# Kernel optimization log

Hardware: AMD Instinct MI355X
Metric: run time of the kernel (lower is better)

The kernel has to match this reference:

```python
"""One inference step of a 4-layer hybrid decoder trunk (interleaved token mixers + SwiGLU FFN)
for a prompt group and a sample group that share the same weights.

Layer i uses token mixer (i mod 2): 0 -> chunked causal gMLP spatial gating (chunks of 128,
per-group masked lower-triangular 128x128 position mixing), 1 -> gated DeltaNet (short causal
conv on q/k/v, per-head decay, delta rule, gated RMSNorm output). Every layer: pre-RMSNorm mixer +
residual, then pre-RMSNorm SwiGLU FFN + residual; one final RMSNorm.

Inputs:
  x_prompt     (BATCH, SEQ, D_MODEL)          new sequences, positions 0..SEQ-1
  x_sample     (DEC_BATCH, DEC_SEQ, D_MODEL)  new tokens at positions PAST_LEN..PAST_LEN+DEC_SEQ-1
  state_delta  (N_DELTA_LAYERS, DEC_BATCH, H_B, DK, DV)        gated-delta recurrent matrices
  state_conv   (N_DELTA_LAYERS, DEC_BATCH, CONV_W-1, QKV_DIM)  last pre-conv q/k/v rows
  followed by the weights.
Returns the tuple:
  y_prompt            (BATCH, SEQ, D_MODEL)
  y_sample            (DEC_BATCH, DEC_SEQ, D_MODEL)
  new_delta_prompt    (N_DELTA_LAYERS, BATCH, H_B, DK, DV)
  new_conv_prompt     (N_DELTA_LAYERS, BATCH, CONV_W-1, QKV_DIM)
  new_delta_sample    (N_DELTA_LAYERS, DEC_BATCH, H_B, DK, DV)
  new_conv_sample     (N_DELTA_LAYERS, DEC_BATCH, CONV_W-1, QKV_DIM)
  new_chunk_v_sample  (N_CHUNK_LAYERS, DEC_BATCH, DEC_SEQ, D_A)   normalised v rows opening a new chunk
"""
import math
import jax, jax.numpy as jnp
from jax import lax

D_MODEL = 1024
BATCH = 8
SEQ = 2048
DEPTH = 4
DEC_BATCH = 128
DEC_SEQ = 1

N_MIXERS = 2
N_CHUNK_LAYERS = (DEPTH + N_MIXERS - 1) // N_MIXERS
N_DELTA_LAYERS = DEPTH // N_MIXERS
CHUNK = 128
D_A = 2 * D_MODEL
H_A = 8
HD_A = D_A // H_A
H_B = 8
DK = 128
DV = 128
KEY_DIM = H_B * DK
VAL_DIM = H_B * DV
QKV_DIM = 2 * KEY_DIM + VAL_DIM
B_IN_DIM = QKV_DIM + VAL_DIM + 2 * H_B
CONV_W = 4
DELTA_CHUNK = 64
D_FF = ((8 * D_MODEL + 3 * 256 - 1) // (3 * 256)) * 256
EPS = 1e-6


def rmsnorm(x, g):
    xf = x.astype(jnp.float32)
    xf = xf * lax.rsqrt(jnp.mean(xf * xf, axis=-1, keepdims=True) + EPS)
    return (xf * g.astype(jnp.float32)).astype(x.dtype)


def l2norm(x):
    xf = x.astype(jnp.float32)
    return xf * lax.rsqrt(jnp.sum(xf * xf, axis=-1, keepdims=True) + EPS)


def swiglu_ffn(h, w_in, w_out):
    gate, up = jnp.split(h @ w_in, 2, axis=-1)
    return (jax.nn.silu(gate) * up) @ w_out


def chunk_spatial_mix(v, w_s, b_s):
    B, T, _ = v.shape
    nc = -(-T // CHUNK)
    pad = nc * CHUNK - T
    vp = jnp.pad(v, ((0, 0), (0, pad), (0, 0))).reshape(B, nc, CHUNK, H_A, HD_A)
    causal = jnp.tril(jnp.ones((CHUNK, CHUNK), dtype=bool))
    w = jnp.where(causal, w_s, jnp.zeros_like(w_s))
    out = jnp.einsum('gts,bcsgd->bctgd', w, vp) + b_s.T[None, None, :, :, None]
    return out.reshape(B, nc * CHUNK, D_A)[:, :T]


def chunk_mlp_mixer(h, w_in, g_v, w_s, b_s, w_out):
    u, v = jnp.split(jax.nn.gelu(h @ w_in), 2, axis=-1)
    v = rmsnorm(v, g_v)
    return (u * chunk_spatial_mix(v, w_s, b_s)) @ w_out, v


def short_conv(buf, x_new, w):
    full = jnp.concatenate([buf.astype(x_new.dtype), x_new], axis=1)
    T = x_new.shape[1]
    y = full[:, 0:T] * w[0]
    for j in range(1, CONV_W):
        y = y + full[:, j:j + T] * w[j]
    return jax.nn.silu(y), full[:, -(CONV_W - 1):]


def delta_recurrent(q, k, v, g, beta, s0):
    def step(S, inp):
        q_t, k_t, v_t, g_t, b_t = inp
        S = S * jnp.exp(g_t)[..., None, None]
        pred = jnp.einsum('bhkv,bhk->bhv', S, k_t)
        S = S + jnp.einsum('bhk,bhv->bhkv', k_t, b_t[..., None] * (v_t - pred))
        return S, jnp.einsum('bhkv,bhk->bhv', S, q_t)
    xs = (jnp.moveaxis(q, 1, 0), jnp.moveaxis(k, 1, 0), jnp.moveaxis(v, 1, 0),
          jnp.moveaxis(g, 1, 0), jnp.moveaxis(beta, 1, 0))
    S, o = lax.scan(step, s0, xs)
    return jnp.moveaxis(o, 0, 1), S


def delta_chunked(q, k, v, g, beta, s0):
    B, T, H, _ = q.shape
    C = DELTA_CHUNK
    nc = T // C

    def blk(a):
        a = a.reshape(B, nc, C, H, *a.shape[3:])
        return jnp.moveaxis(jnp.moveaxis(a, 1, 0), 2, 3)

    q, k, v, g, beta = blk(q), blk(k), blk(v), blk(g), blk(beta)
    gc = jnp.cumsum(g, axis=-1)
    idx = jnp.arange(C)
    incl = idx[:, None] >= idx[None, :]
    strict = idx[:, None] > idx[None, :]
    diff = gc[..., :, None] - gc[..., None, :]
    decay = jnp.where(incl, jnp.exp(jnp.where(incl, diff, 0.0)), 0.0)
    kb = k * beta[..., None]
    L = jnp.where(strict, jnp.einsum('...id,...jd->...ij', kb, k) * decay, 0.0)
    eye = jnp.eye(C, dtype=jnp.float32)
    Tm = lax.linalg.triangular_solve(eye + L, jnp.broadcast_to(eye, L.shape),
                                     left_side=True, lower=True)
    u = Tm @ (v * beta[..., None])
    w = Tm @ (kb * jnp.exp(gc)[..., None])
    A = jnp.einsum('...id,...jd->...ij', q, k) * decay

    def step(S, inp):
        q_c, k_c, u_c, w_c, gc_c, A_c = inp
        v_new = u_c - jnp.einsum('bhck,bhkv->bhcv', w_c, S)
        o = (jnp.einsum('bhck,bhkv->bhcv', q_c * jnp.exp(gc_c)[..., None], S)
             + jnp.einsum('bhij,bhjv->bhiv', A_c, v_new))
        g_last = gc_c[..., -1:]
        S = (S * jnp.exp(g_last)[..., None]
             + jnp.einsum('bhck,bhcv->bhkv', k_c * jnp.exp(g_last - gc_c)[..., None], v_new))
        return S, o

    S, o = lax.scan(step, s0, (q, k, u, w, gc, A))
    o = jnp.moveaxis(jnp.moveaxis(o, 3, 2), 0, 1).reshape(B, T, H, -1)
    return o, S


def delta_mixer(h, conv_buf, s0, w_in, w_conv, a_log, dt_bias, g_o, w_out, chunked):
    B, T, _ = h.shape
    proj = h @ w_in
    qkv_raw, gate, ba = jnp.split(proj, [QKV_DIM, QKV_DIM + VAL_DIM], axis=-1)
    qkv, new_buf = short_conv(conv_buf, qkv_raw, w_conv)
    q, k, v = jnp.split(qkv, [KEY_DIM, 2 * KEY_DIM], axis=-1)
    q = l2norm(q.reshape(B, T, H_B, DK)) * (DK ** -0.5)
    k = l2norm(k.reshape(B, T, H_B, DK))
    v = v.reshape(B, T, H_B, DV).astype(jnp.float32)
    b_raw, a_raw = jnp.split(ba.astype(jnp.float32), 2, axis=-1)
    beta = jax.nn.sigmoid(b_raw)
    g = -jnp.exp(a_log.astype(jnp.float32)) * jax.nn.softplus(a_raw + dt_bias.astype(jnp.float32))
    if chunked:
        o, s_new = delta_chunked(q, k, v, g, beta, s0.astype(jnp.float32))
    else:
        o, s_new = delta_recurrent(q, k, v, g, beta, s0.astype(jnp.float32))
    o = rmsnorm(o, g_o) * jax.nn.silu(gate.reshape(B, T, H_B, DV).astype(jnp.float32))
    return o.reshape(B, T, VAL_DIM).astype(h.dtype) @ w_out, new_buf, s_new


def run_trunk(x, conv_in, delta_in, p, chunked):
    v_rows, conv_out, delta_out = [], [], []
    for i in range(DEPTH):
        h = rmsnorm(x, p['norm_mix'][i])
        j = i // N_MIXERS
        if i % N_MIXERS == 0:
            y, v = chunk_mlp_mixer(h, p['a_w_in'][j], p['a_v_norm'][j], p['a_w_spatial'][j],
                                   p['a_b_spatial'][j], p['a_w_out'][j])
            v_rows.append(v)
        else:
            y, cb, s = delta_mixer(h, conv_in[j], delta_in[j], p['b_w_in'][j], p['b_w_conv'][j],
                                   p['b_a_log'][j], p['b_dt_bias'][j], p['b_o_norm'][j],
                                   p['b_w_out'][j], chunked)
            conv_out.append(cb)
            delta_out.append(s)
        x = x + y
        x = x + swiglu_ffn(rmsnorm(x, p['norm_ffn'][i]), p['ffn_w_in'][i], p['ffn_w_out'][i])
    return rmsnorm(x, p['norm_final']), v_rows, conv_out, delta_out


def setup_inputs(seed: int = 0) -> dict:
    key = jax.random.key(seed)
    ks = jax.random.split(key, 24)
    f32 = jnp.float32
    NA, NB = N_CHUNK_LAYERS, N_DELTA_LAYERS

    def nrm(k, shape, scale):
        return jax.random.normal(k, shape, f32) * scale

    def gain(k, shape):
        return 1.0 + 0.05 * jax.random.normal(k, shape, f32)

    dt = jnp.exp(jax.random.uniform(ks[16], (NB, H_B), f32, math.log(1e-3), math.log(1e-1)))
    return {
        'x_prompt': nrm(ks[0], (BATCH, SEQ, D_MODEL), 1.0),
        'x_sample': nrm(ks[1], (DEC_BATCH, DEC_SEQ, D_MODEL), 1.0),
        'state_delta': nrm(ks[2], (NB, DEC_BATCH, H_B, DK, DV), 0.1),
        'state_conv': nrm(ks[3], (NB, DEC_BATCH, CONV_W - 1, QKV_DIM), 1.0),
        'norm_mix': gain(ks[4], (DEPTH, D_MODEL)),
        'norm_ffn': gain(ks[5], (DEPTH, D_MODEL)),
        'norm_final': gain(ks[6], (D_MODEL,)),
        'a_w_in': nrm(ks[7], (NA, D_MODEL, 2 * D_A), D_MODEL ** -0.5),
        'a_v_norm': gain(ks[8], (NA, D_A)),
        'a_w_spatial': nrm(ks[9], (NA, H_A, CHUNK, CHUNK), 0.5 * CHUNK ** -0.5),
        'a_b_spatial': 1.0 + 0.1 * jax.random.normal(ks[10], (NA, H_A, CHUNK), f32),
        'a_w_out': nrm(ks[11], (NA, D_A, D_MODEL), 0.5 * D_A ** -0.5),
        'b_w_in': nrm(ks[12], (NB, D_MODEL, B_IN_DIM), D_MODEL ** -0.5),
        'b_w_conv': nrm(ks[13], (NB, CONV_W, QKV_DIM), CONV_W ** -0.5),
        'b_a_log': jnp.log(jax.random.uniform(ks[14], (NB, H_B), f32, 1.0, 16.0)),
        'b_dt_bias': dt + jnp.log(-jnp.expm1(-dt)),
        'b_o_norm': gain(ks[15], (NB, DV)),
        'b_w_out': nrm(ks[17], (NB, VAL_DIM, D_MODEL), 0.5 * VAL_DIM ** -0.5),
        'ffn_w_in': nrm(ks[18], (DEPTH, D_MODEL, 2 * D_FF), D_MODEL ** -0.5),
        'ffn_w_out': nrm(ks[19], (DEPTH, D_FF, D_MODEL), 0.5 * D_FF ** -0.5),
    }


def reference(x_prompt, x_sample, state_delta, state_conv, norm_mix, norm_ffn, norm_final,
              a_w_in, a_v_norm, a_w_spatial, a_b_spatial, a_w_out,
              b_w_in, b_w_conv, b_a_log, b_dt_bias, b_o_norm, b_w_out,
              ffn_w_in, ffn_w_out):
    p = {'norm_mix': norm_mix, 'norm_ffn': norm_ffn, 'norm_final': norm_final,
         'a_w_in': a_w_in, 'a_v_norm': a_v_norm, 'a_w_spatial': a_w_spatial,
         'a_b_spatial': a_b_spatial, 'a_w_out': a_w_out,
         'b_w_in': b_w_in, 'b_w_conv': b_w_conv, 'b_a_log': b_a_log, 'b_dt_bias': b_dt_bias,
         'b_o_norm': b_o_norm, 'b_w_out': b_w_out,
         'ffn_w_in': ffn_w_in, 'ffn_w_out': ffn_w_out}
    conv0 = jnp.zeros((N_DELTA_LAYERS, BATCH, CONV_W - 1, QKV_DIM), x_prompt.dtype)
    delta0 = jnp.zeros((N_DELTA_LAYERS, BATCH, H_B, DK, DV), jnp.float32)
    y_prompt, _, conv_p, delta_p = run_trunk(x_prompt, conv0, delta0, p, True)
    y_sample, v_s, conv_s, delta_s = run_trunk(x_sample, state_conv, state_delta, p, False)
    new_delta_prompt = jnp.stack(delta_p)
    new_conv_prompt = jnp.stack(conv_p)
    new_delta_sample = jnp.stack(delta_s)
    new_conv_sample = jnp.stack(conv_s)
    new_chunk_v_sample = jnp.stack(v_s)
    return (y_prompt, y_sample, new_delta_prompt, new_conv_prompt,
            new_delta_sample, new_conv_sample, new_chunk_v_sample)
```

## Files before the change

kernel.hip:

```cpp
#include <hip/hip_runtime.h>
#include <hip/hip_cooperative_groups.h>
#include <cstdio>
#include <cstdint>
namespace cg = cooperative_groups;

#ifndef MULTI_LAUNCH
#define MULTI_LAUNCH 0
#endif

#define LAS __attribute__((address_space(3)))
typedef unsigned short bf16_t;
typedef short bf16x8 __attribute__((ext_vector_type(8)));
typedef float f32x4 __attribute__((ext_vector_type(4)));
typedef float f32x2 __attribute__((ext_vector_type(2)));
typedef unsigned u32x4 __attribute__((ext_vector_type(4)));
typedef unsigned u32x2 __attribute__((ext_vector_type(2)));

constexpr int D = 1024, MP = 16384, MS = 128, MT = MP + MS;
constexpr int DA = 2048, DFF = 2816, NFIN = 5632, QKV = 3072, BIN = 4112;
constexpr float EPS = 1e-6f;
constexpr int NPHASE = 28;

constexpr size_t al(size_t x) { return (x + 255) & ~(size_t)255; }
constexpr size_t W_AIN = 0;
// ... 333 lines not shown
                    ss[bj] += ((x0[0] * x0[0] + x0[1] * x0[1]) + (x0[2] * x0[2] + x0[3] * x0[3])) + ((x1[0] * x1[0] + x1[1] * x1[1]) + (x1[2] * x1[2] + x1[3] * x1[3])); }
                ss[0] += __shfl_xor(ss[0], 16); ss[1] += __shfl_xor(ss[1], 16); ss[0] += __shfl_xor(ss[0], 32); ss[1] += __shfl_xor(ss[1], 32);
                if (fq == 0) *(f32x2*)(ssq_out + (size_t)row * 32 + (u.pn * 4 + wc) * 2) = ss; }
            asm volatile("" ::: "memory"); }
    }
    __device__ __forceinline__ int brow(int tau, int n) const { return 32 * tau + 16 * n; }
    __device__ __forceinline__ void sk(int row, int tau, int fq, const f32x4 v0, const f32x4 v1) const {
        float ss = 0.f;
#pragma unroll
        for (int n = 0; n < 2; ++n) {
            const int c = 32 * tau + 16 * n + 4 * fq; const size_t o = (size_t)row * D + c;
            const u32x2 xo = *(const u32x2*)(xb + o);
            const f32x4 x = (f32x4){bf_lo(xo.x), bf_hi(xo.x), bf_lo(xo.y), bf_hi(xo.y)} + (n ? v1 : v0);
            u32x2 w; w.x = pk_bf16(x[0], x[1]); w.y = pk_bf16(x[2], x[3]); *(u32x2*)(xb + o) = w;
            ss += (x[0] * x[0] + x[1] * x[1]) + (x[2] * x[2] + x[3] * x[3]); }
        ss += __shfl_xor(ss, 16); ss += __shfl_xor(ss, 32);
        if (fq == 0) ssq_out[(size_t)row * 32 + tau] = ss;
    }
};

template <class Epi>
__device__ __forceinline__ void skinny_gemm(unsigned char* shm, const bf16_t* Xs, const bf16_t* Bt, int K, int ntiles, const Epi& E, int first, int stride) {
    const int tid = opaque_tid(), w = tid >> 6, lane = tid & 63, fr = lane & 15, fq = lane >> 4;
    const int kper = K >> 3, kbeg = w * kper;
    f32x4* red = (f32x4*)shm;
    for (int tau = first; tau < ntiles; tau += stride) {
        f32x4 acc[8][2];
#pragma unroll
        for (int m = 0; m < 8; ++m) { acc[m][0] = (f32x4){0.f, 0.f, 0.f, 0.f}; acc[m][1] = (f32x4){0.f, 0.f, 0.f, 0.f}; }
        const bf16_t* bp0 = Bt + (size_t)(E.brow(tau, 0) + fr) * K + kbeg + 8 * fq;
        const bf16_t* bp1 = Bt + (size_t)(E.brow(tau, 1) + fr) * K + kbeg + 8 * fq;
        const bf16_t* ap = Xs + (size_t)fr * K + kbeg + 8 * fq;
        for (int k = 0; k < kper; k += 32) {
            const bf16x8 b0 = *(const bf16x8*)(bp0 + k), b1 = *(const bf16x8*)(bp1 + k);
            bf16x8 a[8];
#pragma unroll
            for (int m = 0; m < 8; ++m) a[m] = *(const bf16x8*)(ap + (size_t)m * 16 * K + k);
#pragma unroll
            for (int m = 0; m < 8; ++m) { acc[m][0] = __builtin_amdgcn_mfma_f32_16x16x32_bf16(b0, a[m], acc[m][0], 0, 0, 0); acc[m][1] = __builtin_amdgcn_mfma_f32_16x16x32_bf16(b1, a[m], acc[m][1], 0, 0, 0); }
        }
#pragma unroll
        for (int m = 0; m < 8; ++m) { red[(w * 16 + m * 2 + 0) * 64 + lane] = acc[m][0]; red[(w * 16 + m * 2 + 1) * 64 + lane] = acc[m][1]; }
        __syncthreads();
        f32x4 v0 = (f32x4){0.f, 0.f, 0.f, 0.f}, v1 = v0;
#pragma unroll
        for (int w2 = 0; w2 < 8; ++w2) { v0 += red[(w2 * 16 + w * 2 + 0) * 64 + lane]; v1 += red[(w2 * 16 + w * 2 + 1) * 64 + lane]; }
        __syncthreads();
        E.sk(MP + 16 * w + fr, tau, fq, v0, v1);
    }
}

__device__ __forceinline__ void transpose_tile(const float* W, int ldw, int k0, int nsrc0, const float* gain, bf16_t* dst, int K, int ndst0, bf16_t* scr, int lane) {
#pragma unroll 4
    for (int i = 0; i < 16; ++i) {
        const int k = 4 * i + (lane >> 4), n4 = (lane & 15) * 4;
        const f32x4 v = *(const f32x4*)(W + (size_t)(k0 + k) * ldw + nsrc0 + n4);
        const float gk = gain ? gain[k0 + k] : 1.f;
        const unsigned p0 = pk_bf16(v[0] * gk, v[1] * gk), p1 = pk_bf16(v[2] * gk, v[3] * gk);
        scr[(n4 + 0) * 72 + k] = (bf16_t)(p0 & 0xffffu); scr[(n4 + 1) * 72 + k] = (bf16_t)(p0 >> 16);
        scr[(n4 + 2) * 72 + k] = (bf16_t)(p1 & 0xffffu); scr[(n4 + 3) * 72 + k] = (bf16_t)(p1 >> 16);
    }
    asm volatile("s_waitcnt lgkmcnt(0)" ::: "memory");
#pragma unroll
    for (int j = 0; j < 8; ++j) { const int n = (lane >> 3) + 8 * j, c = lane & 7;
        const u32x4 o = *(const u32x4*)(scr + n * 72 + 8 * c); *(u32x4*)(dst + (size_t)(ndst0 + n) * K + k0 + 8 * c) = o; }
    asm volatile("s_waitcnt lgkmcnt(0)" ::: "memory");
}
__device__ __forceinline__ void phase_pre(const Params& p, unsigned char* shm) {
    const int tid = opaque_tid(), w = tid >> 6, lane = tid & 63;
    const int gw = blockIdx.x * 8 + w, NGW = gridDim.x * 8, gt = blockIdx.x * 512 + tid, NGT = gridDim.x * 512;
    unsigned char* ws = p.ws;
    float* ssq = (float*)(ws + A_SSQ);
    bf16_t* xb = (bf16_t*)(ws + A_XB);
    for (int row = gw; row < MT; row += NGW) {
        const float* src = row < MP ? p.in[0] + (size_t)row * D : p.in[1] + (size_t)(row - MP) * D;
        float ss = 0.f;
#pragma unroll
        for (int j = 0; j < 4; ++j) { const f32x4 v = *(const f32x4*)(src + 4 * lane + 256 * j); ss += (v[0] * v[0] + v[1] * v[1]) + (v[2] * v[2] + v[3] * v[3]);
            u32x2 o; o.x = pk_bf16(v[0], v[1]); o.y = pk_bf16(v[2], v[3]); *(u32x2*)(xb + (size_t)row * D + 4 * lane + 256 * j) = o; }
        ss = wave_sum(ss);
        if (lane < 32) ssq[(size_t)row * 32 + lane] = lane == 0 ? ss : 0.f;
    }
    bf16_t* wba = (bf16_t*)(ws + W_BA);
    if (gt < 2 * 16 * 1024) { const int i = gt;     const int j = i >> 14, n = (i >> 10) & 15, k = i & 1023;
        const float v = p.in[12][((size_t)j * 1024 + k) * BIN + 4096 + n] * p.in[4][(2 * j + 1) * 1024 + k];
        wba[i] = (bf16_t)(pk_bf16(v, 0.f) & 0xffffu); }
    bf16_t* scr = (bf16_t*)(shm + w * 9216);
    for (int it = gw; it < 14080; it += NGW) {
        int r = it;
        if (r < 2048) { const int j = r >> 10; r &= 1023; const int kt = r >> 6, nt = r & 63;
            transpose_tile(p.in[7] + (size_t)j * 1024 * 4096, 4096, kt * 64, nt * 64, p.in[4] + (2 * j) * 1024, (bf16_t*)(ws + W_AIN) + (size_t)j * 4096 * 1024, 1024, nt * 64, scr, lane); continue; }
        r -= 2048;
        if (r < 1024) { const int j = r >> 9; r &= 511; const int kt = r >> 4, nt = r & 15;
            transpose_tile(p.in[11] + (size_t)j * 2048 * 1024, 1024, kt * 64, nt * 64, nullptr, (bf16_t*)(ws + W_AOUT) + (size_t)j * 1024 * 2048, 2048, nt * 64, scr, lane); continue; }
        r -= 1024;
        if (r < 2048) { const int j = r >> 10; r &= 1023; const int kt = r >> 6, nt = r & 63;
            transpose_tile(p.in[12] + (size_t)j * 1024 * BIN, BIN, kt * 64, nt * 64, p.in[4] + (2 * j + 1) * 1024, (bf16_t*)(ws + W_BIN) + (size_t)j * 4096 * 1024, 1024, nt * 64, scr, lane); continue; }
        r -= 2048;
        if (r < 512) { const int j = r >> 8; r &= 255; const int kt = r >> 4, nt = r & 15;
            transpose_tile(p.in[17] + (size_t)j * 1024 * 1024, 1024, kt * 64, nt * 64, nullptr, (bf16_t*)(ws + W_BOUT) + (size_t)j * 1024 * 1024, 1024, nt * 64, scr, lane); continue; }
        r -= 512;
        if (r < 5632) { const int l = r / 1408; r -= l * 1408; const int kt = r / 88, nt = r - kt * 88; const int nd = nt * 64, pn = nd >> 8, hh = (nd >> 7) & 1, ii = nd & 127;
            transpose_tile(p.in[18] + (size_t)l * 1024 * NFIN, NFIN, kt * 64, hh * DFF + 128 * pn + ii, p.in[5] + l * 1024, (bf16_t*)(ws + W_FIN) + (size_t)l * NFIN * 1024, 1024, nd, scr, lane); continue; }
        r -= 5632;
        { const int l = r / 704; r -= l * 704; const int kt = r >> 4, nt = r & 15;
            transpose_tile(p.in[19] + (size_t)l * DFF * 1024, 1024, kt * 64, nt * 64, nullptr, (bf16_t*)(ws + W_FOUT) + (size_t)l * 1024 * DFF, DFF, nt * 64, scr, lane); }
    }
}

__device__ __forceinline__ void phase_mix(const Params& p, int j, unsigned char* shm) {
    const int tid = opaque_tid(), w = tid >> 6, lane = tid & 63, fr = lane & 15, fq = lane >> 4;
    unsigned char* ws = p.ws;
    const bf16_t* VT = (const bf16_t*)(ws + R_VT); const bf16_t* U = (const bf16_t*)(ws + R_U); bf16_t* P = (bf16_t*)(ws + R_P);
    const float* Wsp = p.in[9] + (size_t)j * 8 * 128 * 128; const float* bsp = p.in[10] + j * 8 * 128; const float* gv = p.in[8] + j * DA;
    float* sred = (float*)shm; float* rvs = (float*)(shm + 16384); bf16_t* Wl = (bf16_t*)(shm + 16384 + 512);
    for (int task = blockIdx.x; task < 256; task += gridDim.x) {
        const int c = task >> 1, hg = task & 1;
        if (tid < 128) { const f32x4* q = (const f32x4*)((const float*)(ws + A_VSQ) + ((size_t)c * 128 + tid) * 32); f32x4 a = q[0];
#pragma unroll
            for (int i = 1; i < 8; ++i) a += q[i];
            rvs[tid] = rsqrtf(((a[0] + a[1]) + (a[2] + a[3])) * (1.f / 2048.f) + EPS); }
        __syncthreads();
        for (int gi = 0; gi < 4; ++gi) {
            const int g = hg * 4 + gi;
            {   const int t = tid >> 2, s0 = (tid & 3) * 32; const float* wrow = Wsp + (size_t)(g * 128 + t) * 128 + s0;
#pragma unroll
                for (int q = 0; q < 8; ++q) { const int s = s0 + 4 * q; f32x4 v = *(const f32x4*)(wrow + 4 * q); const f32x4 r4 = *(const f32x4*)(rvs + s); v = v * r4;
                    v[0] = (s + 0 <= t) ? v[0] : 0.f; v[1] = (s + 1 <= t) ? v[1] : 0.f; v[2] = (s + 2 <= t) ? v[2] : 0.f; v[3] = (s + 3 <= t) ? v[3] : 0.f;
                    u32x2 o; o.x = pk_bf16(v[0], v[1]); o.y = pk_bf16(v[2], v[3]); *(u32x2*)(Wl + t * 136 + s) = o; } }
            __syncthreads();
            f32x4 acc[8][2];
#pragma unroll
            for (int m = 0; m < 8; ++m) { acc[m][0] = (f32x4){0.f, 0.f, 0.f, 0.f}; acc[m][1] = (f32x4){0.f, 0.f, 0.f, 0.f}; }
            const bf16_t* bp = VT + (size_t)(g * 256 + 32 * w + 8 * (fr >> 2) + (fr & 3)) * MP + c * 128 + 8 * fq;
#pragma unroll
            for (int ks = 0; ks < 4; ++ks) {
                const bf16x8 b0 = *(const bf16x8*)(bp + 32 * ks), b1 = *(const bf16x8*)(bp + (size_t)4 * MP + 32 * ks);
#pragma unroll
                for (int m = 0; m < 8; ++m) if (32 * ks <= 16 * m + 15) {
                    const bf16x8 a = *(const bf16x8*)(Wl + (16 * m + fr) * 136 + 32 * ks + 8 * fq);
                    acc[m][0] = __builtin_amdgcn_mfma_f32_16x16x32_bf16(b0, a, acc[m][0], 0, 0, 0); acc[m][1] = __builtin_amdgcn_mfma_f32_16x16x32_bf16(b1, a, acc[m][1], 0, 0, 0); }
            }
#pragma unroll
            for (int m = 0; m < 8; ++m) { const int t = 16 * m + fr; const float bias = bsp[g * 128 + t]; const size_t row = (size_t)c * 128 + t;
                const int col = g * 256 + 32 * w + 8 * fq; const f32x4 ga = *(const f32x4*)(gv + col), gb = *(const f32x4*)(gv + col + 4);
                const u32x4 uu = *(const u32x4*)(U + row * DA + col); const f32x4 m0 = ga * acc[m][0] + bias, m1 = gb * acc[m][1] + bias;
                u32x4 o; o.x = pk_bf16(bf_lo(uu.x) * m0[0], bf_hi(uu.x) * m0[1]); o.y = pk_bf16(bf_lo(uu.y) * m0[2], bf_hi(uu.y) * m0[3]);
                o.z = pk_bf16(bf_lo(uu.z) * m1[0], bf_hi(uu.z) * m1[1]); o.w = pk_bf16(bf_lo(uu.w) * m1[2], bf_hi(uu.w) * m1[3]);
                *(u32x4*)(P + row * DA + col) = o; }
            __syncthreads();
        }
    }
    const int gw = blockIdx.x * 8 + w;
    if (gw < MS) {
        const int b = gw; const float* vs = (const float*)(ws + A_VS) + (size_t)b * DA; float* vout = p.out + O_CV + ((size_t)j * MS + b) * DA;
        f32x4 v[8]; float ss = 0.f;
#pragma unroll
        for (int i = 0; i < 8; ++i) { v[i] = *(const f32x4*)(vs + i * 256 + lane * 4); ss += (v[i][0] * v[i][0] + v[i][1] * v[i][1]) + (v[i][2] * v[i][2] + v[i][3] * v[i][3]); }
        ss = wave_sum(ss); const float rv = rsqrtf(ss * (1.f / 2048.f) + EPS);
#pragma unroll
        for (int i = 0; i < 8; ++i) { const int col = i * 256 + lane * 4; const f32x4 vn = v[i] * rv * *(const f32x4*)(gv + col);
            *(f32x4*)(vout + col) = vn;
            const float w00 = Wsp[(size_t)i * 128 * 128], b0 = bsp[i * 128];
            const f32x4 mx = vn * w00 + b0; const size_t o = (size_t)(MP + b) * DA + col; const u32x2 uu = *(const u32x2*)(U + o);
            u32x2 r; r.x = pk_bf16(bf_lo(uu.x) * mx[0], bf_hi(uu.x) * mx[1]); r.y = pk_bf16(bf_lo(uu.y) * mx[2], bf_hi(uu.y) * mx[3]); *(u32x2*)(P + o) = r; }
    }
}
// ... 43 lines not shown
                float y[8];
#pragma unroll
                for (int e = 0; e < 4; ++e) { y[e] = a0[e] * wa[0][e] + a1[e] * wa[1][e] + a2[e] * wa[2][e] + a3[e] * wa[3][e]; y[4 + e] = a0[4 + e] * wb[0][e] + a1[4 + e] * wb[1][e] + a2[4 + e] * wb[2][e] + a3[4 + e] * wb[3][e]; }
                float ss = 0.f;
#pragma unroll
                for (int e = 0; e < 8; ++e) { y[e] = silu_f(y[e]); ss += y[e] * y[e]; }
                float sc = 1.f;
                if (i < 4) { ss = sum16(ss); sc = rsqrtf(ss + EPS); if (i < 2) sc *= 0.08838834764831845f; }
                u32x4 o; o.x = pk_bf16(y[0] * sc, y[1] * sc); o.y = pk_bf16(y[2] * sc, y[3] * sc); o.z = pk_bf16(y[4] * sc, y[5] * sc); o.w = pk_bf16(y[6] * sc, y[7] * sc);
                bf16_t* dst = (i < 2 ? QN : (i < 4 ? KN : VV)) + (size_t)row * D + (c0 & 1023);
                *(u32x4*)dst = o;
                win[0] = win[1]; win[1] = win[2]; win[2] = cur[r];
            }
        }
        {   const int row = row0 + (lane >> 3), hh = lane & 7;
            const float braw = ba[(size_t)row * 16 + hh], araw = ba[(size_t)row * 16 + 8 + hh];
            const float beta = 1.f / (1.f + expf(-braw));
            const float xs = araw + p.in[15][lj * 8 + hh]; const float sp = xs > 20.f ? xs : log1pf(expf(xs));
            const float gg = -expf(p.in[14][lj * 8 + hh]) * sp;
            be[(size_t)row * 16 + hh] = beta; be[(size_t)row * 16 + 8 + hh] = gg; }
    }
    for (int sb = w * (int)gridDim.x + (int)blockIdx.x; sb < MS; sb += NGW) {
        const int b = sb, row = MP + sb;
#pragma unroll 1
        for (int i = 0; i < 6; ++i) {
            const int c0 = i * 512 + lane * 8;
            float raw[4][8];
            unpack8(*(const u32x4*)(PROJ + (size_t)row * 4096 + c0), raw[3]);
#pragma unroll
            for (int jj = 0; jj < 3; ++jj) { const float* sp_ = sconv + ((size_t)b * 3 + jj) * QKV + c0; const f32x4 a = *(const f32x4*)sp_, c = *(const f32x4*)(sp_ + 4);
                raw[jj][0] = a[0]; raw[jj][1] = a[1]; raw[jj][2] = a[2]; raw[jj][3] = a[3]; raw[jj][4] = c[0]; raw[jj][5] = c[1]; raw[jj][6] = c[2]; raw[jj][7] = c[3]; }
            float* oc = p.out + O_CS + ((size_t)lj * MS + b) * 3 * QKV + c0;
#pragma unroll
            for (int jj = 0; jj < 3; ++jj) { const int sj = jj + 1;
                *(f32x4*)(oc + (size_t)jj * QKV) = (f32x4){raw[sj][0], raw[sj][1], raw[sj][2], raw[sj][3]}; *(f32x4*)(oc + (size_t)jj * QKV + 4) = (f32x4){raw[sj][4], raw[sj][5], raw[sj][6], raw[sj][7]}; }
            float y[8];
#pragma unroll
            for (int e = 0; e < 8; ++e) y[e] = 0.f;
#pragma unroll
            for (int jj = 0; jj < 4; ++jj) { const f32x4 wa = *(const f32x4*)(wconv + (size_t)jj * QKV + c0), wb = *(const f32x4*)(wconv + (size_t)jj * QKV + c0 + 4);
                y[0] += raw[jj][0] * wa[0]; y[1] += raw[jj][1] * wa[1]; y[2] += raw[jj][2] * wa[2]; y[3] += raw[jj][3] * wa[3];
                y[4] += raw[jj][4] * wb[0]; y[5] += raw[jj][5] * wb[1]; y[6] += raw[jj][6] * wb[2]; y[7] += raw[jj][7] * wb[3]; }
            float ss = 0.f;
#pragma unroll
            for (int e = 0; e < 8; ++e) { y[e] = silu_f(y[e]); ss += y[e] * y[e]; }
            float sc = 1.f;
            if (i < 4) { ss = sum16(ss); sc = rsqrtf(ss + EPS); if (i < 2) sc *= 0.08838834764831845f; }
            u32x4 o; o.x = pk_bf16(y[0] * sc, y[1] * sc); o.y = pk_bf16(y[2] * sc, y[3] * sc); o.z = pk_bf16(y[4] * sc, y[5] * sc); o.w = pk_bf16(y[6] * sc, y[7] * sc);
            bf16_t* dst = (i < 2 ? QN : (i < 4 ? KN : VV)) + (size_t)row * D + (c0 & 1023);
            *(u32x4*)dst = o;
        }
        if (lane < 8) {
            const float braw = ba[(size_t)row * 16 + lane], araw = ba[(size_t)row * 16 + 8 + lane];
            const float beta = 1.f / (1.f + expf(-braw));
            const float xs = araw + p.in[15][lj * 8 + lane]; const float sp = xs > 20.f ? xs : log1pf(expf(xs));
            const float gg = -expf(p.in[14][lj * 8 + lane]) * sp;
            be[(size_t)row * 16 + lane] = beta; be[(size_t)row * 16 + 8 + lane] = gg;
        }
    }
}

__device__ __forceinline__ void phase_prep(const Params& p, int lj, unsigned char* shm) {
    const int tid = opaque_tid(), w = tid >> 6, lane = tid & 63, fr = lane & 15, fq = lane >> 4;
    const int grp = w >> 2, wl = w & 3, gtid = tid & 255;
    unsigned char* ws = p.ws; bf16_t* QN = (bf16_t*)(ws + R_QN); bf16_t* KN = (bf16_t*)(ws + R_KN); bf16_t* VV = (bf16_t*)(ws + R_VV); bf16_t* PROJ = (bf16_t*)(ws + R_PROJ);
    const float* BE = (const float*)(ws + A_BE); float* EGL = (float*)(ws + A_BA);
    float* Lf = (float*)(shm + grp * 18432); float* gcs = Lf + 64 * 68; float* bts = gcs + 64;
    for (int it = 0; it < 4; ++it) {
        const int task = blockIdx.x * 8 + it * 2 + grp;
        if (task >= 2048) break;
        const int b = task >> 8, h = (task >> 5) & 7, n = task & 31; const size_t r0 = (size_t)b * 2048 + n * 64;
        if (wl == 0) {
            float g = BE[(r0 + lane) * 16 + 8 + h]; const float bt = BE[(r0 + lane) * 16 + h];
#pragma unroll
            for (int o = 1; o < 64; o <<= 1) { const float t = __shfl_up(g, o); if (lane >= o) g += t; }
            gcs[lane] = g; bts[lane] = bt; if (lane == 63) EGL[task] = expf(g);
        }
        __syncthreads();
        {
            const int ib = wl; bf16x8 kf[4], qf[4];
#pragma unroll
            for (int ks = 0; ks < 4; ++ks) { kf[ks] = *(const bf16x8*)(KN + (r0 + 16 * ib + fr) * D + h * 128 + 32 * ks + 8 * fq); qf[ks] = *(const bf16x8*)(QN + (r0 + 16 * ib + fr) * D + h * 128 + 32 * ks + 8 * fq); }
            const int i = 16 * ib + fr; const float gi = gcs[i], bi = bts[i];
            for (int jb = 0; jb < 4; ++jb) {
                bf16_t* adst = PROJ + (r0 + i) * 4096 + h * 128 + 16 * jb + 4 * fq;
                if (jb > ib) { *(u32x2*)adst = (u32x2){0u, 0u}; continue; }
                f32x4 aK = (f32x4){0.f, 0.f, 0.f, 0.f}, aQ = aK;
#pragma unroll
                for (int ks = 0; ks < 4; ++ks) { const bf16x8 bfr = *(const bf16x8*)(KN + (r0 + 16 * jb + fr) * D + h * 128 + 32 * ks + 8 * fq);
                    aK = __builtin_amdgcn_mfma_f32_16x16x32_bf16(bfr, kf[ks], aK, 0, 0, 0); aQ = __builtin_amdgcn_mfma_f32_16x16x32_bf16(bfr, qf[ks], aQ, 0, 0, 0); }
                f32x4 Lv, Av;
#pragma unroll
                for (int r = 0; r < 4; ++r) { const int j = 16 * jb + 4 * fq + r; const float e = (i >= j) ? __expf(gi - gcs[j]) : 0.f; Lv[r] = (i > j) ? bi * aK[r] * e : 0.f; Av[r] = aQ[r] * e; }
                *(f32x4*)(Lf + i * 68 + 16 * jb + 4 * fq) = Lv;
                u32x2 o; o.x = pk_bf16(Av[0], Av[1]); o.y = pk_bf16(Av[2], Av[3]); *(u32x2*)adst = o;
            }
        }
        u32x4 qreg[4];
        { const int row = gtid >> 2, seg = gtid & 3;
#pragma unroll
          for (int e = 0; e < 4; ++e) qreg[e] = *(const u32x4*)(QN + (r0 + row) * D + h * 128 + seg * 32 + 8 * e); }
        float x[64];
        { const bf16_t* src = (wl < 2 ? VV : KN) + r0 * D + h * 128 + (wl & 1) * 64 + lane;
#pragma unroll
          for (int i = 0; i < 64; ++i) x[i] = __uint_as_float((unsigned)src[(size_t)i * D] << 16); }
        asm volatile("s_waitcnt vmcnt(0)" ::: "memory");
        __syncthreads();
        { const int row = gtid >> 2, seg = gtid & 3; const float e = __expf(gcs[row]);
#pragma unroll
          for (int q = 0; q < 4; ++q) { u32x4 o; o.x = pk_bf16(bf_lo(qreg[q].x) * e, bf_hi(qreg[q].x) * e); o.y = pk_bf16(bf_lo(qreg[q].y) * e, bf_hi(qreg[q].y) * e); o.z = pk_bf16(bf_lo(qreg[q].z) * e, bf_hi(qreg[q].z) * e); o.w = pk_bf16(bf_lo(qreg[q].w) * e, bf_hi(qreg[q].w) * e);
              *(u32x4*)(QN + (r0 + row) * D + h * 128 + seg * 32 + 8 * q) = o; } }
        const int col = (wl & 1) * 64 + lane;
        if (wl >= 2) {
            const float gl = gcs[63];
            bf16_t* kd = PROJ + (r0 + (col >> 1)) * 4096 + 1024 + h * 128 + (col & 1) * 64;
#pragma unroll
            for (int c8 = 0; c8 < 8; ++c8) { float t[8];
#pragma unroll
                for (int e = 0; e < 8; ++e) t[e] = x[c8 * 8 + e] * __expf(gl - gcs[c8 * 8 + e]);
                u32x4 o; o.x = pk_bf16(t[0], t[1]); o.y = pk_bf16(t[2], t[3]); o.z = pk_bf16(t[4], t[5]); o.w = pk_bf16(t[6], t[7]); *(u32x4*)(kd + c8 * 8) = o; }
#pragma unroll
            for (int i = 0; i < 64; ++i) x[i] *= bts[i] * __expf(gcs[i]);
        } else {
#pragma unroll
            for (int i = 0; i < 64; ++i) x[i] *= bts[i];
        }
#pragma unroll
        for (int i = 1; i < 64; ++i) {
            float a0 = x[i], a1 = 0.f, a2 = 0.f, a3 = 0.f;
#pragma unroll
            for (int j4 = 0; j4 < i; j4 += 4) { const f32x4 l4 = *(const f32x4*)(Lf + i * 68 + j4);
                a0 -= l4[0] * x[j4]; if (j4 + 1 < i) a1 -= l4[1] * x[j4 + 1]; if (j4 + 2 < i) a2 -= l4[2] * x[j4 + 2]; if (j4 + 3 < i) a3 -= l4[3] * x[j4 + 3]; }
            x[i] = (a0 + a1) + (a2 + a3);
        }
        if (wl < 2) {
            bf16_t* ut = VV + (r0 + (col >> 1)) * D + h * 128 + (col & 1) * 64;
#pragma unroll
            for (int c8 = 0; c8 < 8; ++c8) { u32x4 o; o.x = pk_bf16(x[c8 * 8 + 0], x[c8 * 8 + 1]); o.y = pk_bf16(x[c8 * 8 + 2], x[c8 * 8 + 3]); o.z = pk_bf16(x[c8 * 8 + 4], x[c8 * 8 + 5]); o.w = pk_bf16(x[c8 * 8 + 6], x[c8 * 8 + 7]); *(u32x4*)(ut + c8 * 8) = o; }
        } else {
            bf16_t* wd = KN + r0 * D + h * 128 + col;
#pragma unroll
            for (int i = 0; i < 64; ++i) wd[(size_t)i * D] = (bf16_t)(pk_bf16(x[i], 0.f) & 0xffffu);
        }
        __syncthreads();
    }
}

__device__ __forceinline__ void phase_scan(const Params& p, int lj, unsigned char* shm) {
    const int tid = opaque_tid(), w = tid >> 6, lane = tid & 63, fr = lane & 15, fq = lane >> 4, cb = w & 3, db = w >> 2;
    unsigned char* ws = p.ws; const bf16_t* QN = (const bf16_t*)(ws + R_QN); const bf16_t* KN = (const bf16_t*)(ws + R_KN); const bf16_t* VV = (const bf16_t*)(ws + R_VV); const bf16_t* PROJ = (const bf16_t*)(ws + R_PROJ);
    const float* EGL = (const float*)(ws + A_BA); bf16_t* OB = (bf16_t*)(ws + R_OB);
    bf16_t* ST = (bf16_t*)shm; bf16_t* VN = (bf16_t*)(shm + 8704);
    for (int task = blockIdx.x; task < 256; task += gridDim.x) {
        const int b = task & 7, h = task >> 5, vq = (task >> 3) & 3;
        f32x4 Sacc[2]; Sacc[0] = (f32x4){0.f, 0.f, 0.f, 0.f}; Sacc[1] = Sacc[0];
        for (int i = tid; i < 8704 / 4; i += 512) ((unsigned*)ST)[i] = 0u;
        __syncthreads();
        const int dvg = vq * 32 + 16 * db + fr, dkr = 16 * w + fr;
#define SCAN_BAR() do { asm volatile("s_waitcnt lgkmcnt(0)" ::: "memory"); __builtin_amdgcn_s_barrier(); asm volatile("" ::: "memory"); } while (0)
        const unsigned offRow = (unsigned)((16 * cb + fr) * D + 8 * fq), offA = (unsigned)((16 * cb + fr) * 4096 + 8 * fq), offKd = (unsigned)((dkr >> 1) * 4096 + 1024 + (dkr & 1) * 64 + 8 * fq), offUt = (unsigned)((dvg >> 1) * D + (dvg & 1) * 64 + 16 * cb + 4 * fq);
        const bf16_t* const bK = KN + (size_t)b * 2048 * D + h * 128; const bf16_t* const bQ = QN + (size_t)b * 2048 * D + h * 128; const bf16_t* const bV = VV + (size_t)b * 2048 * D + h * 128;
        const bf16_t* const bP = PROJ + (size_t)b * 2048 * 4096 + h * 128;
        bf16_t* const bO = OB + (size_t)b * 2048 * D + h * 128 + vq * 32; const unsigned offO = (unsigned)((16 * cb + fr) * D + 16 * db + 4 * fq);
#define SCAN_LOADC(N_, wf_, ut_) do { const int nn_ = (N_) < 32 ? (N_) : 31; \
            _Pragma("unroll") for (int ks = 0; ks < 4; ++ks) wf_[ks] = *(const bf16x8*)(bK + (size_t)nn_ * 64 * D + offRow + 32 * ks); \
            ut_ = *(const u32x2*)(bV + (size_t)nn_ * 64 * D + offUt); } while (0)
#define SCAN_LOADN(N_, qf_, af_, kdf_) do { const int nn_ = (N_) < 32 ? (N_) : 31; \
            _Pragma("unroll") for (int ks = 0; ks < 2; ++ks) kdf_[ks] = *(const bf16x8*)(bP + (size_t)nn_ * 64 * 4096 + offKd + 32 * ks); \
            _Pragma("unroll") for (int ks = 0; ks < 4; ++ks) qf_[ks] = *(const bf16x8*)(bQ + (size_t)nn_ * 64 * D + offRow + 32 * ks); \
            _Pragma("unroll") for (int ks = 0; ks < 2; ++ks) af_[ks] = *(const bf16x8*)(bP + (size_t)nn_ * 64 * 4096 + offA + 32 * ks); } while (0)
#define SCAN_STEP(N_, wf, utw, qf, af, kdf, nqf, naf, nkdf) do { const int n_ = (N_); \
            SCAN_LOADN(n_ + 1, nqf, naf, nkdf); \
            const float egs_ = EGL[(b * 8 + h) * 32 + n_]; \
            bf16x8 sf[4]; \
            _Pragma("unroll") for (int ks = 0; ks < 4; ++ks) sf[ks] = *(const bf16x8*)(ST + (16 * db + fr) * 136 + 32 * ks + 8 * fq); \
            f32x4 acc = (f32x4){0.f, 0.f, 0.f, 0.f}, oacc = acc; \
            _Pragma("unroll") for (int ks = 0; ks < 4; ++ks) acc = __builtin_amdgcn_mfma_f32_16x16x32_bf16(wf[ks], sf[ks], acc, 0, 0, 0); \
            { u32x2 o; o.x = pk_bf16(bf_lo(utw.x) - acc[0], bf_hi(utw.x) - acc[1]); o.y = pk_bf16(bf_lo(utw.y) - acc[2], bf_hi(utw.y) - acc[3]); *(u32x2*)(VN + (16 * db + fr) * 72 + 16 * cb + 4 * fq) = o; } \
            SCAN_LOADC(n_ + 2, wf, utw); \
            SCAN_BAR(); \
            _Pragma("unroll") for (int dvb = 0; dvb < 2; ++dvb) { Sacc[dvb] = Sacc[dvb] * egs_; \
                _Pragma("unroll") for (int ks = 0; ks < 2; ++ks) { const bf16x8 vnd = *(const bf16x8*)(VN + (16 * dvb + fr) * 72 + 32 * ks + 8 * fq); Sacc[dvb] = __builtin_amdgcn_mfma_f32_16x16x32_bf16(kdf[ks], vnd, Sacc[dvb], 0, 0, 0); } \
                u32x2 o; o.x = pk_bf16(Sacc[dvb][0], Sacc[dvb][1]); o.y = pk_bf16(Sacc[dvb][2], Sacc[dvb][3]); *(u32x2*)(ST + (16 * dvb + fr) * 136 + 16 * w + 4 * fq) = o; } \
            _Pragma("unroll") for (int ks = 0; ks < 4; ++ks) oacc = __builtin_amdgcn_mfma_f32_16x16x32_bf16(sf[ks], qf[ks], oacc, 0, 0, 0); \
            _Pragma("unroll") for (int ks = 0; ks < 2; ++ks) { const bf16x8 vnf = *(const bf16x8*)(VN + (16 * db + fr) * 72 + 32 * ks + 8 * fq); oacc = __builtin_amdgcn_mfma_f32_16x16x32_bf16(vnf, af[ks], oacc, 0, 0, 0); } \
            { u32x2 o; o.x = pk_bf16(oacc[0], oacc[1]); o.y = pk_bf16(oacc[2], oacc[3]); *(u32x2*)(bO + (size_t)n_ * 64 * D + offO) = o; } \
            SCAN_BAR(); } while (0)
        bf16x8 wf0[4], wf1[4], qfa[4], afa[2], kda[2], qfb[4], afb[2], kdb[2]; u32x2 ut0, ut1;
        SCAN_LOADC(0, wf0, ut0); SCAN_LOADN(0, qfa, afa, kda); SCAN_LOADC(1, wf1, ut1);
#pragma unroll 1
        for (int n = 0; n < 32; n += 2) {
            SCAN_STEP(n,     wf0, ut0, qfa, afa, kda, qfb, afb, kdb);
            SCAN_STEP(n + 1, wf1, ut1, qfb, afb, kdb, qfa, afa, kda);
        }
#undef SCAN_STEP
#undef SCAN_LOADC
#undef SCAN_LOADN
#undef SCAN_BAR
        float* So = p.out + O_DP + (((size_t)lj * 8 + b) * 8 + h) * 16384;
#pragma unroll
        for (int dvb = 0; dvb < 2; ++dvb)
#pragma unroll
            for (int r = 0; r < 4; ++r) So[(size_t)(16 * w + 4 * fq + r) * 128 + vq * 32 + 16 * dvb + fr] = Sacc[dvb][r];
        __syncthreads();
    }
}

__device__ __forceinline__ void phase_onorm(const Params& p, int lj, unsigned char* shm) {
    const int tid = opaque_tid(), w = tid >> 6, lane = tid & 63;
    const int gw = blockIdx.x * 8 + w, NGW = gridDim.x * 8;
    unsigned char* ws = p.ws; const bf16_t* OB = (const bf16_t*)(ws + R_OB); const bf16_t* PROJ = (const bf16_t*)(ws + R_PROJ); bf16_t* OG = (bf16_t*)(ws + R_OG);
    const bf16_t* QN = (const bf16_t*)(ws + R_QN); const bf16_t* KN = (const bf16_t*)(ws + R_KN); const bf16_t* VV = (const bf16_t*)(ws + R_VV);
    const float* BE = (const float*)(ws + A_BE); const float* go = p.in[16] + lj * 128;
    {
        float* pex = (float*)shm; float* oex = pex + 8 * 128;
        const int task = blockIdx.x * 4 + (w >> 1), half = __builtin_amdgcn_readfirstlane(w & 1);
        const bool live = task < MS * 8;
        const int b = live ? task >> 3 : 0, h = task & 7; const size_t row = MP + b;
        const float* S0 = p.in[2] + (((size_t)lj * MS + b) * 8 + h) * 16384 + (size_t)half * 64 * 128; float* S1 = p.out + O_DS + (((size_t)lj * MS + b) * 8 + h) * 16384 + (size_t)half * 64 * 128;
        f32x2 Sr[64];
#pragma unroll
        for (int i = 0; i < 64; ++i) Sr[i] = *(const f32x2*)(S0 + (size_t)i * 128 + 2 * lane);
        const unsigned kw = *(const unsigned*)(KN + row * D + h * 128 + 2 * lane), qw = *(const unsigned*)(QN + row * D + h * 128 + 2 * lane), vw = *(const unsigned*)(VV + row * D + h * 128 + 2 * lane);
        const float ka = bf_lo(kw), kb = bf_hi(kw), qa = bf_lo(qw), qb = bf_hi(qw), va = bf_lo(vw), vb = bf_hi(vw);
        const float beta = BE[row * 16 + h], eg = expf(BE[row * 16 + 8 + h]);
        f32x2 pp = (f32x2){0.f, 0.f};
#pragma unroll
        for (int i2 = 0; i2 < 32; ++i2) {
            const float kv0 = __int_as_float(__builtin_amdgcn_readlane(__float_as_int(ka), 32 * half + i2)), kv1 = __int_as_float(__builtin_amdgcn_readlane(__float_as_int(kb), 32 * half + i2));
            pp += Sr[2 * i2] * kv0 + Sr[2 * i2 + 1] * kv1; }
        *(f32x2*)(pex + w * 128 + 2 * lane) = pp;
        __syncthreads();
        { const f32x2 other = *(const f32x2*)(pex + (w ^ 1) * 128 + 2 * lane); pp += other; }
        const float d0 = beta * (va - eg * pp[0]), d1 = beta * (vb - eg * pp[1]);
        f32x2 oo = (f32x2){0.f, 0.f};
#pragma unroll
        for (int i2 = 0; i2 < 32; ++i2) {
            const float kv0 = __int_as_float(__builtin_amdgcn_readlane(__float_as_int(ka), 32 * half + i2)), kv1 = __int_as_float(__builtin_amdgcn_readlane(__float_as_int(kb), 32 * half + i2));
            const float qv0 = __int_as_float(__builtin_amdgcn_readlane(__float_as_int(qa), 32 * half + i2)), qv1 = __int_as_float(__builtin_amdgcn_readlane(__float_as_int(qb), 32 * half + i2));
            const f32x2 n0 = (f32x2){Sr[2 * i2][0] * eg + kv0 * d0, Sr[2 * i2][1] * eg + kv0 * d1}, n1 = (f32x2){Sr[2 * i2 + 1][0] * eg + kv1 * d0, Sr[2 * i2 + 1][1] * eg + kv1 * d1};
            if (live) { *(f32x2*)(S1 + (size_t)(2 * i2) * 128 + 2 * lane) = n0; *(f32x2*)(S1 + (size_t)(2 * i2 + 1) * 128 + 2 * lane) = n1; }
            oo += n0 * qv0 + n1 * qv1; }
        *(f32x2*)(oex + w * 128 + 2 * lane) = oo;
        __syncthreads();
        { const f32x2 other = *(const f32x2*)(oex + (w ^ 1) * 128 + 2 * lane); oo += other; }
        const float ss = wave_sum(oo[0] * oo[0] + oo[1] * oo[1]); const float r = rsqrtf(ss * (1.f / 128.f) + EPS);
        const unsigned gwd = *(const unsigned*)(PROJ + row * 4096 + QKV + h * 128 + 2 * lane);
        if (live && half == 0) *(unsigned*)(OG + row * D + h * 128 + 2 * lane) = pk_bf16(oo[0] * r * go[2 * lane] * silu_f(bf_lo(gwd)), oo[1] * r * go[2 * lane + 1] * silu_f(bf_hi(gwd)));
    }
    for (int row = gw; row < MP; row += NGW) {
#pragma unroll
        for (int i = 0; i < 2; ++i) {
            const int c0 = i * 512 + lane * 8;
            const u32x4 ow = *(const u32x4*)(OB + (size_t)row * D + c0); const u32x4 gwd = *(const u32x4*)(PROJ + (size_t)row * 4096 + QKV + c0);
            float o[8] = {bf_lo(ow.x), bf_hi(ow.x), bf_lo(ow.y), bf_hi(ow.y), bf_lo(ow.z), bf_hi(ow.z), bf_lo(ow.w), bf_hi(ow.w)};
            float gt[8] = {bf_lo(gwd.x), bf_hi(gwd.x), bf_lo(gwd.y), bf_hi(gwd.y), bf_lo(gwd.z), bf_hi(gwd.z), bf_lo(gwd.w), bf_hi(gwd.w)};
            float ss = 0.f;
#pragma unroll
            for (int e = 0; e < 8; ++e) ss += o[e] * o[e];
            ss = sum16(ss); const float r = rsqrtf(ss * (1.f / 128.f) + EPS);
            const f32x4 ga = *(const f32x4*)(go + (c0 & 127)), gb = *(const f32x4*)(go + (c0 & 127) + 4);
            u32x4 r4; r4.x = pk_bf16(o[0] * r * ga[0] * silu_f(gt[0]), o[1] * r * ga[1] * silu_f(gt[1])); r4.y = pk_bf16(o[2] * r * ga[2] * silu_f(gt[2]), o[3] * r * ga[3] * silu_f(gt[3]));
            r4.z = pk_bf16(o[4] * r * gb[0] * silu_f(gt[4]), o[5] * r * gb[1] * silu_f(gt[5])); r4.w = pk_bf16(o[6] * r * gb[2] * silu_f(gt[6]), o[7] * r * gb[3] * silu_f(gt[7]));
            *(u32x4*)(OG + (size_t)row * D + c0) = r4;
        }
    }
}

__device__ __forceinline__ void phase_final(const Params& p) {
    const int tid = opaque_tid(), w = tid >> 6, lane = tid & 63;
    const int gw = blockIdx.x * 8 + w, NGW = gridDim.x * 8;
    const bf16_t* xbf = (const bf16_t*)(p.ws + A_XB); const float* ssq = (const float*)(p.ws + A_SSQ) + (size_t)8 * MT * 32; const float* gf = p.in[6];
    for (int row = gw; row < MT; row += NGW) {
        const float rs = rs_of(ssq, row); float* dst = p.out + (size_t)row * D;
#pragma unroll
        for (int j = 0; j < 4; ++j) { const int c = 4 * lane + 256 * j; const u32x2 xo = *(const u32x2*)(xbf + (size_t)row * D + c);
            *(f32x4*)(dst + c) = (f32x4){bf_lo(xo.x), bf_hi(xo.x), bf_lo(xo.y), bf_hi(xo.y)} * rs * *(const f32x4*)(gf + c); }
    }
}

#define XB_TMO      128
// ... 161 lines not shown
```

Before: 3.164 ms.

## Restructure delta-rule scan prefetch and hoist K-fragment loads in chunk prep

```diff
diff --git a/kernel.hip b/kernel.hip
--- a/kernel.hip
+++ b/kernel.hip
@@ -439,7 +439,7 @@
         if (lane < 32) ssq[(size_t)row * 32 + lane] = lane == 0 ? ss : 0.f;
     }
     bf16_t* wba = (bf16_t*)(ws + W_BA);
-    if (gt < 2 * 16 * 1024) { const int i = gt;     const int j = i >> 14, n = (i >> 10) & 15, k = i & 1023;
+    for (int i = gt; i < 2 * 16 * 1024; i += NGT) { const int j = i >> 14, n = (i >> 10) & 15, k = i & 1023;
         const float v = p.in[12][((size_t)j * 1024 + k) * BIN + 4096 + n] * p.in[4][(2 * j + 1) * 1024 + k];
         wba[i] = (bf16_t)(pk_bf16(v, 0.f) & 0xffffu); }
     bf16_t* scr = (bf16_t*)(shm + w * 9216);
@@ -649,12 +649,18 @@
 #pragma unroll
             for (int ks = 0; ks < 4; ++ks) { kf[ks] = *(const bf16x8*)(KN + (r0 + 16 * ib + fr) * D + h * 128 + 32 * ks + 8 * fq); qf[ks] = *(const bf16x8*)(QN + (r0 + 16 * ib + fr) * D + h * 128 + 32 * ks + 8 * fq); }
             const int i = 16 * ib + fr; const float gi = gcs[i], bi = bts[i];
+            bf16x8 ball[4][4];
+#pragma unroll
+            for (int jb = 0; jb < 4; ++jb) { const int jl = jb <= ib ? jb : ib;
+#pragma unroll
+                for (int ks = 0; ks < 4; ++ks) ball[jb][ks] = *(const bf16x8*)(KN + (r0 + 16 * jl + fr) * D + h * 128 + 32 * ks + 8 * fq); }
+#pragma unroll
             for (int jb = 0; jb < 4; ++jb) {
                 bf16_t* adst = PROJ + (r0 + i) * 4096 + h * 128 + 16 * jb + 4 * fq;
                 if (jb > ib) { *(u32x2*)adst = (u32x2){0u, 0u}; continue; }
                 f32x4 aK = (f32x4){0.f, 0.f, 0.f, 0.f}, aQ = aK;
 #pragma unroll
-                for (int ks = 0; ks < 4; ++ks) { const bf16x8 bfr = *(const bf16x8*)(KN + (r0 + 16 * jb + fr) * D + h * 128 + 32 * ks + 8 * fq);
+                for (int ks = 0; ks < 4; ++ks) { const bf16x8 bfr = ball[jb][ks];
                     aK = __builtin_amdgcn_mfma_f32_16x16x32_bf16(bfr, kf[ks], aK, 0, 0, 0); aQ = __builtin_amdgcn_mfma_f32_16x16x32_bf16(bfr, qf[ks], aQ, 0, 0, 0); }
                 f32x4 Lv, Av;
 #pragma unroll
@@ -725,45 +731,44 @@
         __syncthreads();
         const int dvg = vq * 32 + 16 * db + fr, dkr = 16 * w + fr;
 #define SCAN_BAR() do { asm volatile("s_waitcnt lgkmcnt(0)" ::: "memory"); __builtin_amdgcn_s_barrier(); asm volatile("" ::: "memory"); } while (0)
-        const unsigned offRow = (unsigned)((16 * cb + fr) * D + 8 * fq), offA = (unsigned)((16 * cb + fr) * 4096 + 8 * fq), offKd = (unsigned)((dkr >> 1) * 4096 + 1024 + (dkr & 1) * 64 + 8 * fq), offUt = (unsigned)((dvg >> 1) * D + (dvg & 1) * 64 + 16 * cb + 4 * fq);
-        const bf16_t* const bK = KN + (size_t)b * 2048 * D + h * 128; const bf16_t* const bQ = QN + (size_t)b * 2048 * D + h * 128; const bf16_t* const bV = VV + (size_t)b * 2048 * D + h * 128;
-        const bf16_t* const bP = PROJ + (size_t)b * 2048 * 4096 + h * 128;
-        bf16_t* const bO = OB + (size_t)b * 2048 * D + h * 128 + vq * 32; const unsigned offO = (unsigned)((16 * cb + fr) * D + 16 * db + 4 * fq);
-#define SCAN_LOADC(N_, wf_, ut_) do { const int nn_ = (N_) < 32 ? (N_) : 31; \
-            _Pragma("unroll") for (int ks = 0; ks < 4; ++ks) wf_[ks] = *(const bf16x8*)(bK + (size_t)nn_ * 64 * D + offRow + 32 * ks); \
-            ut_ = *(const u32x2*)(bV + (size_t)nn_ * 64 * D + offUt); } while (0)
-#define SCAN_LOADN(N_, qf_, af_, kdf_) do { const int nn_ = (N_) < 32 ? (N_) : 31; \
-            _Pragma("unroll") for (int ks = 0; ks < 2; ++ks) kdf_[ks] = *(const bf16x8*)(bP + (size_t)nn_ * 64 * 4096 + offKd + 32 * ks); \
-            _Pragma("unroll") for (int ks = 0; ks < 4; ++ks) qf_[ks] = *(const bf16x8*)(bQ + (size_t)nn_ * 64 * D + offRow + 32 * ks); \
-            _Pragma("unroll") for (int ks = 0; ks < 2; ++ks) af_[ks] = *(const bf16x8*)(bP + (size_t)nn_ * 64 * 4096 + offA + 32 * ks); } while (0)
-#define SCAN_STEP(N_, wf, utw, qf, af, kdf, nqf, naf, nkdf) do { const int n_ = (N_); \
-            SCAN_LOADN(n_ + 1, nqf, naf, nkdf); \
-            const float egs_ = EGL[(b * 8 + h) * 32 + n_]; \
-            bf16x8 sf[4]; \
-            _Pragma("unroll") for (int ks = 0; ks < 4; ++ks) sf[ks] = *(const bf16x8*)(ST + (16 * db + fr) * 136 + 32 * ks + 8 * fq); \
-            f32x4 acc = (f32x4){0.f, 0.f, 0.f, 0.f}, oacc = acc; \
-            _Pragma("unroll") for (int ks = 0; ks < 4; ++ks) acc = __builtin_amdgcn_mfma_f32_16x16x32_bf16(wf[ks], sf[ks], acc, 0, 0, 0); \
-            { u32x2 o; o.x = pk_bf16(bf_lo(utw.x) - acc[0], bf_hi(utw.x) - acc[1]); o.y = pk_bf16(bf_lo(utw.y) - acc[2], bf_hi(utw.y) - acc[3]); *(u32x2*)(VN + (16 * db + fr) * 72 + 16 * cb + 4 * fq) = o; } \
-            SCAN_LOADC(n_ + 2, wf, utw); \
-            SCAN_BAR(); \
-            _Pragma("unroll") for (int dvb = 0; dvb < 2; ++dvb) { Sacc[dvb] = Sacc[dvb] * egs_; \
-                _Pragma("unroll") for (int ks = 0; ks < 2; ++ks) { const bf16x8 vnd = *(const bf16x8*)(VN + (16 * dvb + fr) * 72 + 32 * ks + 8 * fq); Sacc[dvb] = __builtin_amdgcn_mfma_f32_16x16x32_bf16(kdf[ks], vnd, Sacc[dvb], 0, 0, 0); } \
-                u32x2 o; o.x = pk_bf16(Sacc[dvb][0], Sacc[dvb][1]); o.y = pk_bf16(Sacc[dvb][2], Sacc[dvb][3]); *(u32x2*)(ST + (16 * dvb + fr) * 136 + 16 * w + 4 * fq) = o; } \
-            _Pragma("unroll") for (int ks = 0; ks < 4; ++ks) oacc = __builtin_amdgcn_mfma_f32_16x16x32_bf16(sf[ks], qf[ks], oacc, 0, 0, 0); \
-            _Pragma("unroll") for (int ks = 0; ks < 2; ++ks) { const bf16x8 vnf = *(const bf16x8*)(VN + (16 * db + fr) * 72 + 32 * ks + 8 * fq); oacc = __builtin_amdgcn_mfma_f32_16x16x32_bf16(vnf, af[ks], oacc, 0, 0, 0); } \
-            { u32x2 o; o.x = pk_bf16(oacc[0], oacc[1]); o.y = pk_bf16(oacc[2], oacc[3]); *(u32x2*)(bO + (size_t)n_ * 64 * D + offO) = o; } \
-            SCAN_BAR(); } while (0)
-        bf16x8 wf0[4], wf1[4], qfa[4], afa[2], kda[2], qfb[4], afb[2], kdb[2]; u32x2 ut0, ut1;
-        SCAN_LOADC(0, wf0, ut0); SCAN_LOADN(0, qfa, afa, kda); SCAN_LOADC(1, wf1, ut1);
-#pragma unroll 1
-        for (int n = 0; n < 32; n += 2) {
-            SCAN_STEP(n,     wf0, ut0, qfa, afa, kda, qfb, afb, kdb);
-            SCAN_STEP(n + 1, wf1, ut1, qfb, afb, kdb, qfa, afa, kda);
-        }
-#undef SCAN_STEP
-#undef SCAN_LOADC
-#undef SCAN_LOADN
+#define SCAN_LOAD(N_, wf_, qf_, af_, kdf_, ut_, eg_) do { const size_t r0_ = (size_t)b * 2048 + (N_) * 64; \
+            _Pragma("unroll") for (int ks = 0; ks < 4; ++ks) { wf_[ks] = *(const bf16x8*)(KN + (r0_ + 16 * cb + fr) * D + h * 128 + 32 * ks + 8 * fq); qf_[ks] = *(const bf16x8*)(QN + (r0_ + 16 * cb + fr) * D + h * 128 + 32 * ks + 8 * fq); } \
+            _Pragma("unroll") for (int ks = 0; ks < 2; ++ks) { af_[ks] = *(const bf16x8*)(PROJ + (r0_ + 16 * cb + fr) * 4096 + h * 128 + 32 * ks + 8 * fq); \
+                kdf_[ks] = *(const bf16x8*)(PROJ + (r0_ + (dkr >> 1)) * 4096 + 1024 + h * 128 + (dkr & 1) * 64 + 32 * ks + 8 * fq); } \
+            ut_ = *(const u32x2*)(VV + (r0_ + (dvg >> 1)) * D + h * 128 + (dvg & 1) * 64 + 16 * cb + 4 * fq); eg_ = EGL[(b * 8 + h) * 32 + (N_)]; } while (0)
+        bf16x8 wf[4], qf[4], af[2], kdf[2]; u32x2 utw; float egl;
+        SCAN_LOAD(0, wf, qf, af, kdf, utw, egl);
+        for (int n = 0; n < 32; ++n) {
+            const size_t r0 = (size_t)b * 2048 + n * 64;
+            bf16x8 nwf[4], nqf[4], naf[2], nkdf[2], sf[4]; u32x2 nutw; float negl;
+            const int nn = n < 31 ? n + 1 : n;
+            SCAN_LOAD(nn, nwf, nqf, naf, nkdf, nutw, negl);
+#pragma unroll
+            for (int ks = 0; ks < 4; ++ks) sf[ks] = *(const bf16x8*)(ST + (16 * db + fr) * 136 + 32 * ks + 8 * fq);
+            f32x4 acc = (f32x4){0.f, 0.f, 0.f, 0.f}, oacc = acc;
+#pragma unroll
+            for (int ks = 0; ks < 4; ++ks) acc = __builtin_amdgcn_mfma_f32_16x16x32_bf16(wf[ks], sf[ks], acc, 0, 0, 0);
+            { u32x2 o; o.x = pk_bf16(bf_lo(utw.x) - acc[0], bf_hi(utw.x) - acc[1]); o.y = pk_bf16(bf_lo(utw.y) - acc[2], bf_hi(utw.y) - acc[3]); *(u32x2*)(VN + (16 * db + fr) * 72 + 16 * cb + 4 * fq) = o; }
+#pragma unroll
+            for (int ks = 0; ks < 4; ++ks) oacc = __builtin_amdgcn_mfma_f32_16x16x32_bf16(sf[ks], qf[ks], oacc, 0, 0, 0);
+            SCAN_BAR();
+#pragma unroll
+            for (int ks = 0; ks < 2; ++ks) { const bf16x8 vnf = *(const bf16x8*)(VN + (16 * db + fr) * 72 + 32 * ks + 8 * fq); oacc = __builtin_amdgcn_mfma_f32_16x16x32_bf16(vnf, af[ks], oacc, 0, 0, 0); }
+            { u32x2 o; o.x = pk_bf16(oacc[0], oacc[1]); o.y = pk_bf16(oacc[2], oacc[3]); *(u32x2*)(OB + (r0 + 16 * cb + fr) * D + h * 128 + vq * 32 + 16 * db + 4 * fq) = o; }
+#pragma unroll
+            for (int dvb = 0; dvb < 2; ++dvb) { Sacc[dvb] = Sacc[dvb] * egl;
+#pragma unroll
+                for (int ks = 0; ks < 2; ++ks) { const bf16x8 vnd = *(const bf16x8*)(VN + (16 * dvb + fr) * 72 + 32 * ks + 8 * fq); Sacc[dvb] = __builtin_amdgcn_mfma_f32_16x16x32_bf16(kdf[ks], vnd, Sacc[dvb], 0, 0, 0); }
+                u32x2 o; o.x = pk_bf16(Sacc[dvb][0], Sacc[dvb][1]); o.y = pk_bf16(Sacc[dvb][2], Sacc[dvb][3]); *(u32x2*)(ST + (16 * dvb + fr) * 136 + 16 * w + 4 * fq) = o; }
+            SCAN_BAR();
+#pragma unroll
+            for (int ks = 0; ks < 4; ++ks) { wf[ks] = nwf[ks]; qf[ks] = nqf[ks]; }
+#pragma unroll
+            for (int ks = 0; ks < 2; ++ks) { af[ks] = naf[ks]; kdf[ks] = nkdf[ks]; }
+            utw = nutw; egl = negl;
+        }
 #undef SCAN_BAR
+#undef SCAN_LOAD
         float* So = p.out + O_DP + (((size_t)lj * 8 + b) * 8 + h) * 16384;
 #pragma unroll
         for (int dvb = 0; dvb < 2; ++dvb)
```

After: 3.148 ms. Within noise of the previous version (-0.5%).
